# Performance work log

Hardware: AMD Instinct MI355X
Metric: run time of the kernel (lower is better)

Reference implementation:

```python
import jax, jax.numpy as jnp
from jax import lax
import numpy as np

D_MODEL = 1024
BATCH = 16
SEQ = 4096
DEPTH = 1
DEC_BATCH = 8
DEC_SEQ = 64
PAST_LEN = 2048

CHUNK = 64
Q_BLOCK = 128
N_MEM = 256
FOX_HEADS = 8
FOX_HEAD_DIM = 64
FOX_WIDTH = FOX_HEADS * FOX_HEAD_DIM
MLA_HEADS = 8
MLA_NOPE_DIM = 64
MLA_ROPE_DIM = 32
MLA_V_DIM = 64
MLA_WIDTH = MLA_HEADS * MLA_V_DIM
MLA_Q_RANK = 384
MLA_KV_RANK = 256
MIX_WIDTH = FOX_WIDTH + MLA_WIDTH
MEM_HEADS = 4
MEM_HEAD_DIM = 128
MEM_WIDTH = MEM_HEADS * MEM_HEAD_DIM
D_FF = -(-8 * D_MODEL // (3 * 256)) * 256
ROPE_THETA = 10000.0
RMS_EPS = 1e-6
FORGET_BIAS_INIT = 3.0
FOX_SCALE = FOX_HEAD_DIM ** -0.5
MLA_SCALE = (MLA_NOPE_DIM + MLA_ROPE_DIM) ** -0.5
MEM_SCALE = MEM_HEAD_DIM ** -0.5
IN_SPLITS = (FOX_WIDTH, FOX_WIDTH, FOX_WIDTH, FOX_HEADS, MLA_Q_RANK, MLA_KV_RANK, MLA_ROPE_DIM)
IN_WIDTH = 3 * FOX_WIDTH + FOX_HEADS + MLA_Q_RANK + MLA_KV_RANK + MLA_ROPE_DIM


def rms_norm(x, g):
    xf = x.astype(jnp.float32)
    y = xf * lax.rsqrt(jnp.mean(xf * xf, axis=-1, keepdims=True) + RMS_EPS)
    return (y * g.astype(jnp.float32)).astype(x.dtype)


def rope_tables(pos):
    half = MLA_ROPE_DIM // 2
    inv = ROPE_THETA ** (-jnp.arange(half, dtype=jnp.float32) / half)
    ang = pos.astype(jnp.float32)[:, None] * inv[None, :]
    return jnp.cos(ang), jnp.sin(ang)


def apply_rope(x, cos, sin):
    xf = x.astype(jnp.float32)
    x1, x2 = jnp.split(xf, 2, axis=-1)
    return jnp.concatenate([x1 * cos - x2 * sin, x2 * cos + x1 * sin], axis=-1).astype(x.dtype)


def attend(q, k, v, q_pos, k_pos, scale, unit, q_bias=None, k_bias=None):
    s = jnp.einsum("bqhd,bkhd->bhqk", q, k).astype(jnp.float32) * scale
    if q_bias is not None:
        s = s + jnp.swapaxes(q_bias, 1, 2)[..., :, None] - jnp.swapaxes(k_bias, 1, 2)[..., None, :]
    visible = (k_pos[None, :] // unit) <= (q_pos[:, None] // unit)
    s = jnp.where(visible, s, -jnp.inf)
    p = jax.nn.softmax(s, axis=-1).astype(v.dtype)
    return jnp.einsum("bhqk,bkhd->bqhd", p, v)


def attend_blocks(q, k, v, q_pos, k_pos, scale, unit, q_bias=None, k_bias=None):
    B, T, H, dk = q.shape
    nb = T // Q_BLOCK
    qb = jnp.swapaxes(q.reshape(B, nb, Q_BLOCK, H, dk), 0, 1)
    pb = q_pos.reshape(nb, Q_BLOCK)
    if q_bias is None:
        out = lax.map(lambda a: attend(a[0], k, v, a[1], k_pos, scale, unit), (qb, pb))
    else:
        bb = jnp.swapaxes(q_bias.reshape(B, nb, Q_BLOCK, H), 0, 1)
        out = lax.map(lambda a: attend(a[0], k, v, a[1], k_pos, scale, unit, a[2], k_bias), (qb, pb, bb))
    return jnp.swapaxes(out, 0, 1).reshape(B, T, H, v.shape[-1])


def project_mixers(h, pos, w_in, b_f, g_cq, w_uq, g_ckv):
    B, T, _ = h.shape
    z = h @ w_in
    offs = np.cumsum(IN_SPLITS)[:-1].tolist()
    q_f, k_f, v_f, f_logit, c_q, c_kv, k_r = jnp.split(z, offs, axis=-1)
    fox_q = q_f.reshape(B, T, FOX_HEADS, FOX_HEAD_DIM)
    fox_k = k_f.reshape(B, T, FOX_HEADS, FOX_HEAD_DIM)
    fox_v = v_f.reshape(B, T, FOX_HEADS, FOX_HEAD_DIM)
    logf = jax.nn.log_sigmoid((f_logit + b_f).astype(jnp.float32))
    cos, sin = rope_tables(pos)
    q_m = (rms_norm(c_q, g_cq) @ w_uq).reshape(B, T, MLA_HEADS, MLA_NOPE_DIM + MLA_ROPE_DIM)
    q_nope, q_rope = jnp.split(q_m, [MLA_NOPE_DIM], axis=-1)
    mla_q = jnp.concatenate([q_nope, apply_rope(q_rope, cos[:, None, :], sin[:, None, :])], axis=-1)
    ckv = rms_norm(c_kv, g_ckv)
    kr = apply_rope(k_r, cos, sin)
    return fox_q, fox_k, fox_v, logf, mla_q, ckv, kr


def mla_keys_values(ckv, kr, w_ukv):
    B, S, _ = ckv.shape
    kv = (ckv @ w_ukv).reshape(B, S, MLA_HEADS, MLA_NOPE_DIM + MLA_V_DIM)
    k_nope, v = jnp.split(kv, [MLA_NOPE_DIM], axis=-1)
    k = jnp.concatenate([k_nope, jnp.broadcast_to(kr[:, :, None, :], (B, S, MLA_HEADS, MLA_ROPE_DIM))], axis=-1)
    return k, v


def memory_kv(mem, g_mem_src, w_mk, w_mv):
    B, M, _ = mem.shape
    m = rms_norm(mem, g_mem_src)
    return ((m @ w_mk).reshape(B, M, MEM_HEADS, MEM_HEAD_DIM),
            (m @ w_mv).reshape(B, M, MEM_HEADS, MEM_HEAD_DIM))


def trunk_layer(x, pos, mem_k, mem_v, past, w):
    (g_mix, w_in, b_f, g_cq, w_uq, g_ckv, w_ukv, g_fox_out, g_mla_out, w_o,
     g_mem, w_mq, w_mo, g_ffn, w_gate, w_up, w_down) = w
    B, T, _ = x.shape
    h = rms_norm(x, g_mix)
    fox_q, fox_k, fox_v, logf, mla_q, ckv, kr = project_mixers(h, pos, w_in, b_f, g_cq, w_uq, g_ckv)
    if past is None:
        cum = jnp.cumsum(logf, axis=1)
        fox_o = attend_blocks(fox_q, fox_k, fox_v, pos, pos, FOX_SCALE, 1, cum, cum)
        mk, mv = mla_keys_values(ckv, kr, w_ukv)
        mla_o = attend_blocks(mla_q, mk, mv, pos, pos, MLA_SCALE, CHUNK)
    else:
        c_fk, c_fv, c_lf, c_ckv, c_kr = past
        P = c_fk.shape[1]
        k_pos = jnp.arange(P + T, dtype=jnp.int32)
        cum = jnp.cumsum(jnp.concatenate([c_lf.astype(jnp.float32), logf], axis=1), axis=1)
        fox_o = attend(fox_q, jnp.concatenate([c_fk, fox_k], axis=1), jnp.concatenate([c_fv, fox_v], axis=1),
                       pos, k_pos, FOX_SCALE, 1, cum[:, P:], cum)
        mk, mv = mla_keys_values(jnp.concatenate([c_ckv, ckv], axis=1), jnp.concatenate([c_kr, kr], axis=1), w_ukv)
        mla_o = attend(mla_q, mk, mv, pos, k_pos, MLA_SCALE, CHUNK)
    mixed = jnp.concatenate([rms_norm(fox_o.reshape(B, T, FOX_WIDTH), g_fox_out),
                             rms_norm(mla_o.reshape(B, T, MLA_WIDTH), g_mla_out)], axis=-1)
    x = x + mixed @ w_o
    q = (rms_norm(x, g_mem) @ w_mq).reshape(B, T, MEM_HEADS, MEM_HEAD_DIM)
    s = jnp.einsum("bqhd,bmhd->bhqm", q, mem_k).astype(jnp.float32) * MEM_SCALE
    p = jax.nn.softmax(s, axis=-1).astype(mem_v.dtype)
    o = jnp.einsum("bhqm,bmhd->bqhd", p, mem_v).reshape(B, T, MEM_WIDTH)
    x = x + o @ w_mo
    hf = rms_norm(x, g_ffn)
    x = x + (jax.nn.silu(hf @ w_gate) * (hf @ w_up)) @ w_down
    return x, (fox_k, fox_v, logf, ckv, kr)


def setup_inputs(seed: int = 0) -> dict:
    key = jax.random.key(seed)
    ks = iter(jax.random.split(key, 40))
    f32 = jnp.float32

    def nrm(shape, scale=1.0):
        return jax.random.normal(next(ks), shape, f32) * scale

    def gain(n):
        return 1.0 + nrm((DEPTH, n), 0.02)

    L = DEPTH
    return {
        "x_prompt": nrm((BATCH, SEQ, D_MODEL)),
        "x_sample": nrm((DEC_BATCH, DEC_SEQ, D_MODEL)),
        "mem_prompt": nrm((BATCH, N_MEM, D_MODEL)),
        "cache_fox_k": nrm((L, DEC_BATCH, PAST_LEN, FOX_HEADS, FOX_HEAD_DIM)),
        "cache_fox_v": nrm((L, DEC_BATCH, PAST_LEN, FOX_HEADS, FOX_HEAD_DIM)),
        "cache_fox_logf": jax.nn.log_sigmoid(FORGET_BIAS_INIT + nrm((L, DEC_BATCH, PAST_LEN, FOX_HEADS))),
        "cache_mla_ckv": nrm((L, DEC_BATCH, PAST_LEN, MLA_KV_RANK)),
        "cache_mla_kr": nrm((L, DEC_BATCH, PAST_LEN, MLA_ROPE_DIM)),
        "cache_mem_k": nrm((L, DEC_BATCH, N_MEM, MEM_HEADS, MEM_HEAD_DIM)),
        "cache_mem_v": nrm((L, DEC_BATCH, N_MEM, MEM_HEADS, MEM_HEAD_DIM)),
        "g_mix": gain(D_MODEL),
        "w_in": nrm((L, D_MODEL, IN_WIDTH), D_MODEL ** -0.5),
        "b_f": FORGET_BIAS_INIT + nrm((L, FOX_HEADS), 0.1),
        "g_cq": gain(MLA_Q_RANK),
        "w_uq": nrm((L, MLA_Q_RANK, MLA_HEADS * (MLA_NOPE_DIM + MLA_ROPE_DIM)), MLA_Q_RANK ** -0.5),
        "g_ckv": gain(MLA_KV_RANK),
        "w_ukv": nrm((L, MLA_KV_RANK, MLA_HEADS * (MLA_NOPE_DIM + MLA_V_DIM)), MLA_KV_RANK ** -0.5),
        "g_fox_out": gain(FOX_WIDTH),
        "g_mla_out": gain(MLA_WIDTH),
        "w_o": nrm((L, MIX_WIDTH, D_MODEL), MIX_WIDTH ** -0.5),
        "g_mem_src": gain(D_MODEL),
        "w_mk": nrm((L, D_MODEL, MEM_WIDTH), D_MODEL ** -0.5),
        "w_mv": nrm((L, D_MODEL, MEM_WIDTH), D_MODEL ** -0.5),
        "g_mem": gain(D_MODEL),
        "w_mq": nrm((L, D_MODEL, MEM_WIDTH), D_MODEL ** -0.5),
        "w_mo": nrm((L, MEM_WIDTH, D_MODEL), MEM_WIDTH ** -0.5),
        "g_ffn": gain(D_MODEL),
        "w_gate": nrm((L, D_MODEL, D_FF), D_MODEL ** -0.5),
        "w_up": nrm((L, D_MODEL, D_FF), D_MODEL ** -0.5),
        "w_down": nrm((L, D_FF, D_MODEL), D_FF ** -0.5),
        "g_final": 1.0 + nrm((D_MODEL,), 0.02),
    }


def reference(x_prompt, x_sample, mem_prompt, cache_fox_k, cache_fox_v, cache_fox_logf,
              cache_mla_ckv, cache_mla_kr, cache_mem_k, cache_mem_v,
              g_mix, w_in, b_f, g_cq, w_uq, g_ckv, w_ukv, g_fox_out, g_mla_out, w_o,
              g_mem_src, w_mk, w_mv, g_mem, w_mq, w_mo, g_ffn, w_gate, w_up, w_down, g_final):
    t_p = x_prompt.shape[1]
    t_s = x_sample.shape[1]
    past_len = cache_fox_k.shape[2]
    pos_p = jnp.arange(t_p, dtype=jnp.int32)
    pos_s = past_len + jnp.arange(t_s, dtype=jnp.int32)
    xp, xs = x_prompt, x_sample
    rows_p, rows_s, mem_p = [], [], []
    for l in range(DEPTH):
        w = (g_mix[l], w_in[l], b_f[l], g_cq[l], w_uq[l], g_ckv[l], w_ukv[l], g_fox_out[l], g_mla_out[l], w_o[l],
             g_mem[l], w_mq[l], w_mo[l], g_ffn[l], w_gate[l], w_up[l], w_down[l])
        mk_p, mv_p = memory_kv(mem_prompt, g_mem_src[l], w_mk[l], w_mv[l])
        xp, rp = trunk_layer(xp, pos_p, mk_p, mv_p, None, w)
        past = (cache_fox_k[l], cache_fox_v[l], cache_fox_logf[l], cache_mla_ckv[l], cache_mla_kr[l])
        xs, rs = trunk_layer(xs, pos_s, cache_mem_k[l], cache_mem_v[l], past, w)
        rows_p.append(rp)
        rows_s.append(rs)
        mem_p.append((mk_p, mv_p))
    y_prompt = rms_norm(xp, g_final)
    y_sample = rms_norm(xs, g_final)
    p_fox_k = jnp.stack([r[0] for r in rows_p])
    p_fox_v = jnp.stack([r[1] for r in rows_p])
    p_fox_logf = jnp.stack([r[2] for r in rows_p])
    p_mla_ckv = jnp.stack([r[3] for r in rows_p])
    p_mla_kr = jnp.stack([r[4] for r in rows_p])
    p_mem_k = jnp.stack([m[0] for m in mem_p])
    p_mem_v = jnp.stack([m[1] for m in mem_p])
    s_fox_k = jnp.stack([r[0] for r in rows_s])
    s_fox_v = jnp.stack([r[1] for r in rows_s])
    s_fox_logf = jnp.stack([r[2] for r in rows_s])
    s_mla_ckv = jnp.stack([r[3] for r in rows_s])
    s_mla_kr = jnp.stack([r[4] for r in rows_s])
    return (y_prompt, y_sample, p_fox_k, p_fox_v, p_fox_logf, p_mla_ckv, p_mla_kr, p_mem_k, p_mem_v,
            s_fox_k, s_fox_v, s_fox_logf, s_mla_ckv, s_mla_kr)
```

## Files before the change

kernel.hip:

```cpp
#include <hip/hip_runtime.h>
#include <hip/hip_cooperative_groups.h>
#include <cstdio>
#include <cstdint>
namespace cg = cooperative_groups;
namespace pg8 {
#define PG8_LAS __attribute__((address_space(3)))
typedef unsigned short bf16_t;
typedef short bf16x8 __attribute__((ext_vector_type(8)));
typedef float f32x4 __attribute__((ext_vector_type(4)));
typedef unsigned u32x4 __attribute__((ext_vector_type(4)));
constexpr int BM = 256, BK = 64, HALF = 128, HTB = HALF * BK * 2  , STAGE_BYTES = 8 * HTB, NXCD = 8, WGM = 8;

__host__ __device__ __forceinline__ int lds_byte(int r, int c) { const int st = (r >> 4) * 2 + (c >> 5), rr = r & 15, cc = c & 31, ob = rr * 64 + cc * 2; return st * 1024 + (ob ^ (((ob >> 9) & 1) << 5)); }
__host__ __device__ __forceinline__ void stage_rc(int b, int& R, int& C) { const int st = b / 1024, sb = b % 1024, swz = sb ^ (((sb >> 9) & 1) << 5); R = (st >> 1) * 16 + swz / 64; C = (st & 1) * 32 + (swz % 64) / 2; }
__host__ __device__ __forceinline__ int perm32(int rho) { const int n = rho >> 4, i = rho & 15; return 8 * (i >> 2) + 4 * n + (i & 3); }

struct Unit { int pm, pn; };
struct Gemm { const bf16_t* A; const bf16_t* Bt; int M, N, K; };

struct StaticOrder {
    int nM, nN, nwg, G, c;
    __host__ __device__ void init(int M, int N, int G_, int c_) { nM = M / BM; nN = N / BM; nwg = nM * nN; G = G_; c = c_; }
    __host__ __device__ bool next(int i, Unit& u) const {
        const long L = (long)i * G + c; if (L >= nwg) return false;
// ... 133 lines not shown
typedef float f32x2 __attribute__((ext_vector_type(2)));
typedef float f32x16 __attribute__((ext_vector_type(16)));
typedef unsigned u32x4 __attribute__((ext_vector_type(4)));
typedef unsigned u32x2 __attribute__((ext_vector_type(2)));
typedef __bf16 bf16x2_t __attribute__((ext_vector_type(2)));

constexpr int MP = 65536, MS = 512, MT = MP + MS, PAST = 2048, SKV = 2112, KVR = MP + 8 * SKV;
constexpr float EPS = 1e-6f, LOG2E = 1.4426950408889634f;
constexpr float QS_FOX = 0.125f * LOG2E, QS_MLA = 0.10206207261596575f * LOG2E, QS_MEM = 0.08838834764831845f * LOG2E;
constexpr int NTHR = 512;

constexpr size_t OFF_Y = 0;
constexpr size_t OFF_P_FOX_K = (size_t)MT * 1024;
constexpr size_t OFF_P_FOX_V = OFF_P_FOX_K + (size_t)MP * 512;
constexpr size_t OFF_P_LOGF = OFF_P_FOX_V + (size_t)MP * 512;
constexpr size_t OFF_P_CKV = OFF_P_LOGF + (size_t)MP * 8;
constexpr size_t OFF_P_KR = OFF_P_CKV + (size_t)MP * 256;
constexpr size_t OFF_P_MEM_K = OFF_P_KR + (size_t)MP * 32;
constexpr size_t OFF_P_MEM_V = OFF_P_MEM_K + (size_t)4096 * 512;
constexpr size_t OFF_S_FOX_K = OFF_P_MEM_V + (size_t)4096 * 512;
constexpr size_t OFF_S_FOX_V = OFF_S_FOX_K + (size_t)MS * 512;
constexpr size_t OFF_S_LOGF = OFF_S_FOX_V + (size_t)MS * 512;
constexpr size_t OFF_S_CKV = OFF_S_LOGF + (size_t)MS * 8;
constexpr size_t OFF_S_KR = OFF_S_CKV + (size_t)MS * 256;
constexpr size_t OUT_TOTAL = OFF_S_KR + (size_t)MS * 32;
static_assert(OUT_TOTAL == 159010816ull, "d_out map");

constexpr size_t MiB = 1u << 20;
constexpr size_t WS_W_IN = 0, WS_W_UQ = 5 * MiB, WS_W_UKV = 6 * MiB, WS_W_O = 7 * MiB, WS_W_MKV = 9 * MiB, WS_W_MQ = 11 * MiB, WS_W_MO = 12 * MiB,
                 WS_W_GU = 13 * MiB, WS_W_D = 24 * MiB, WS_ROPE = 30 * MiB, WS_SSQ = 31 * MiB, WS_CUM = 33 * MiB, WS_MEMK = 36 * MiB, WS_MEMV = 42 * MiB,
                 WS_MN = 48 * MiB, WS_XN = 56 * MiB  , WS_D = 185 * MiB;
constexpr size_t WS_ZS = WS_D, WS_QF = 282 * MiB, WS_KF = 347 * MiB, WS_VF = 428 * MiB, WS_CQR = 509 * MiB, WS_CKVB = 558 * MiB, WS_KRB = 599 * MiB,
                 WS_MQ = 605 * MiB, WS_MKN = 702 * MiB, WS_MV = 783 * MiB, WS_END = 864 * MiB;
constexpr size_t WS_XB = WS_D, WS_CQ = 314 * MiB, WS_CO = 379 * MiB, WS_H = 444 * MiB;
static_assert(WS_H + (size_t)MT * 2816 * 2 <= WS_END, "H overlay");
static_assert(WS_ZS + (size_t)MT * 384 * 4 <= WS_QF && WS_QF + (size_t)MT * 512 * 2 <= WS_KF && WS_KF + (size_t)KVR * 512 * 2 <= WS_VF && WS_VF + (size_t)KVR * 512 * 2 <= WS_CQR, "map1");
static_assert(WS_CQR + (size_t)MT * 384 * 2 <= WS_CKVB && WS_CKVB + (size_t)KVR * 256 * 2 <= WS_KRB && WS_KRB + (size_t)KVR * 32 * 2 <= WS_MQ && WS_MQ + (size_t)MT * 768 * 2 <= WS_MKN, "map2");
static_assert(WS_MKN + (size_t)KVR * 512 * 2 <= WS_MV && WS_MV + (size_t)KVR * 512 * 2 <= WS_END && WS_XN + (size_t)MT * 1024 * 2 <= WS_D, "map3");
static_assert(WS_XB + (size_t)MT * 1024 * 2 <= WS_CQ && WS_CQ + (size_t)MT * 512 * 2 <= WS_CO && WS_CO + (size_t)MT * 512 * 2 <= WS_H, "map4");

struct Params { const float* in[31]; float* out; unsigned char* ws; int ph_lo, ph_hi; };

__device__ __forceinline__ unsigned pk2(float lo, float hi) { f32x2 v = {lo, hi}; bf16x2_t b = __builtin_convertvector(v, bf16x2_t); return __builtin_bit_cast(unsigned, b); }
__device__ __forceinline__ u32x2 pk4(f32x4 v) { return (u32x2){pk2(v[0], v[1]), pk2(v[2], v[3])}; }
__device__ __forceinline__ float dot4(f32x4 v) { return (v[0] * v[0] + v[1] * v[1]) + (v[2] * v[2] + v[3] * v[3]); }
__device__ __forceinline__ float wave_sum(float v) {
#pragma unroll
    for (int o = 1; o < 64; o <<= 1) v += __shfl_xor(v, o);
    return v;
}
__device__ __forceinline__ int kvrow(int r) { return r < MP ? r : MP + ((r - MP) >> 6) * SKV + PAST + ((r - MP) & 63); }
__device__ __forceinline__ int rowpos(int r) { return r < MP ? (r & 4095) : PAST + ((r - MP) & 63); }
#define LDS_WAIT() asm volatile("s_waitcnt lgkmcnt(0)" ::: "memory")

__constant__ double ROPE_INV[16] = {1.0, 0.5623413251903491, 0.31622776601683794, 0.1778279410038923, 0.1, 0.05623413251903491, 0.031622776601683794, 0.01778279410038923,
                                    0.01, 0.005623413251903491, 0.0031622776601683794, 0.001778279410038923, 0.001, 0.0005623413251903491, 0.00031622776601683794, 0.0001778279410038923};

#define EPI_ARGS const pg8::f32x4 (&acc)[2][2][4][2], const pg8::Unit& u, int wr, int wc, int fr, int fq
#define FOR_AI_M _Pragma("unroll") for (int ai = 0; ai < 2; ++ai) _Pragma("unroll") for (int m = 0; m < 4; ++m)
#define FOR_BJ_N _Pragma("unroll") for (int bj = 0; bj < 2; ++bj) _Pragma("unroll") for (int n = 0; n < 2; ++n)

struct Epi1 {
    static constexpr bool PERM = false, AFTER_DRAIN = false;
    bf16_t *QF, *KF, *VF, *CQR; float *ZS, *SSQQ, *out;
    __device__ __forceinline__ void operator()(EPI_ARGS) const {
        const int pn = u.pn, row0 = u.pm * 256 + wr * 64 + fr, cw = wc * 32 + 4 * fq; const bool samp = u.pm >= 256;
// ... 206 lines not shown
                    const bf16x8 vf = __builtin_shufflevector(lo, hh, 0, 1, 2, 3, 4, 5, 6, 7);
                    o[db] = __builtin_amdgcn_mfma_f32_32x32x16_bf16(vf, pf[st], o[db], 0, 0, 0);
                }
        }
        if (t + 1 < NT) ATT_STORE(buf ^ 1);
        __syncthreads();
    }
    if (wact) {
        const float lt = lrun + __shfl_xor(lrun, 32), inv = 1.0f / lt;
        bf16_t* op = d.O + (size_t)(wid * 32 + r32) * d.ldo + 4 * hi;
#pragma unroll
        for (int db = 0; db < VSUB; ++db)
#pragma unroll
            for (int g = 0; g < 4; ++g) { const f32x4 v = (f32x4){o[db][4 * g], o[db][4 * g + 1], o[db][4 * g + 2], o[db][4 * g + 3]} * inv; *(u32x2*)(op + db * 32 + 8 * g) = pk4(v); }
    }
#undef ATT_LOAD
#undef ATT_STORE
}

__device__ __forceinline__ void transpose_item(const float* __restrict__ W, int ldw, int srccol0, int nvalid, const float* __restrict__ gk,
                                               bf16_t* WT, int K, int dstrow0, int k0, LAS float* scr, int lane) {
#pragma unroll 8
    for (int i = 0; i < 32; ++i) { const int kk = 2 * i + (lane >> 5), n = lane & 31; float v = 0.f;
        if (n < nvalid) { v = W[(size_t)(k0 + kk) * ldw + srccol0 + n]; if (gk) v *= gk[k0 + kk]; }
        scr[kk * 33 + n] = v; }
    LDS_WAIT();
    const int c = lane & 7;
#pragma unroll
    for (int j = 0; j < 4; ++j) { const int n = (lane >> 3) + 8 * j; const LAS float* s = scr + (8 * c) * 33 + n;
        u32x4 o; o.x = pk2(s[0 * 33], s[1 * 33]); o.y = pk2(s[2 * 33], s[3 * 33]); o.z = pk2(s[4 * 33], s[5 * 33]); o.w = pk2(s[6 * 33], s[7 * 33]);
        *(u32x4*)(WT + (size_t)(dstrow0 + n) * K + k0 + 8 * c) = o; }
    LDS_WAIT();
}
__device__ __forceinline__ void rms_row_to_bf16(const float* xrow, const float* g, bf16_t* orow, int lane) {
    f32x4 v[4]; float s = 0.f;
#pragma unroll
    for (int j = 0; j < 4; ++j) { v[j] = ((const f32x4*)xrow)[lane + 64 * j]; s += dot4(v[j]); }
    const float rstd = rsqrtf(wave_sum(s) * (1.0f / 1024.0f) + EPS);
#pragma unroll
    for (int j = 0; j < 4; ++j) { const f32x4 gg = ((const f32x4*)g)[lane + 64 * j]; ((u32x2*)orow)[lane + 64 * j] = pk4(v[j] * rstd * gg); }
}
__device__ __forceinline__ void cvt_rows(const float* src, bf16_t* dst, int nrows, int W8, int rpg, int drow0, int dstride, size_t gtid, size_t gthreads) {
    const size_t total = (size_t)nrows * W8;
    for (size_t idx = gtid; idx < total; idx += gthreads) {
        const int row = (int)(idx / W8), c8 = (int)(idx % W8), drow = drow0 + (row / rpg) * dstride + (row % rpg);
        const f32x4 a = *(const f32x4*)(src + idx * 8), b = *(const f32x4*)(src + idx * 8 + 4);
        *(u32x4*)(dst + ((size_t)drow * W8 + c8) * 8) = (u32x4){pk2(a[0], a[1]), pk2(a[2], a[3]), pk2(b[0], b[1]), pk2(b[2], b[3])};
    }
}

constexpr int LDS_BYTES = 135168;
__global__ void __launch_bounds__(NTHR, 2) fwd_kernel(Params P) {
    extern __shared__ __attribute__((aligned(16))) unsigned char lds_raw[];
    LAS unsigned char* lds = (LAS unsigned char*)lds_raw;
    cg::grid_group grid = cg::this_grid();
    const int wid = __builtin_amdgcn_readfirstlane(threadIdx.x >> 6);
    const int G = gridDim.x, bx = blockIdx.x;
#define FRESH_TID() int tid_ = threadIdx.x; asm volatile("" : "+v"(tid_)); const int tid = tid_, lane = tid & 63; (void)lane; const size_t gtid = (size_t)bx * NTHR + tid; (void)gtid
    const int vcu = (G % 8 == 0) ? (bx % 8) * (G / 8) + bx / 8 : bx;
    const int gw = bx * 8 + wid, NGW = G * 8;
    const size_t gthreads = (size_t)G * NTHR;
    unsigned char* ws = P.ws; float* out = P.out;
    bf16_t *W_IN = (bf16_t*)(ws + WS_W_IN), *W_UQ = (bf16_t*)(ws + WS_W_UQ), *W_UKV = (bf16_t*)(ws + WS_W_UKV), *W_O = (bf16_t*)(ws + WS_W_O), *W_MKV = (bf16_t*)(ws + WS_W_MKV),
           *W_MQ = (bf16_t*)(ws + WS_W_MQ), *W_MO = (bf16_t*)(ws + WS_W_MO), *W_GU = (bf16_t*)(ws + WS_W_GU), *W_D = (bf16_t*)(ws + WS_W_D);
    float *COS = (float*)(ws + WS_ROPE), *SIN = COS + 4096 * 16;
    float *SSQQ = (float*)(ws + WS_SSQ), *SSQ1 = SSQQ + MT, *SSQ2 = SSQ1 + MT, *SSQ3 = SSQ2 + MT;
    float* CUM = (float*)(ws + WS_CUM);
    bf16_t *MEMK = (bf16_t*)(ws + WS_MEMK), *MEMV = (bf16_t*)(ws + WS_MEMV), *MN = (bf16_t*)(ws + WS_MN), *XN = (bf16_t*)(ws + WS_XN), *ATT = XN;
    float* ZS = (float*)(ws + WS_ZS);
    bf16_t *QF = (bf16_t*)(ws + WS_QF), *KF = (bf16_t*)(ws + WS_KF), *VF = (bf16_t*)(ws + WS_VF), *CQR = (bf16_t*)(ws + WS_CQR), *CKVB = (bf16_t*)(ws + WS_CKVB), *KRB = (bf16_t*)(ws + WS_KRB),
           *MQ = (bf16_t*)(ws + WS_MQ), *MKN = (bf16_t*)(ws + WS_MKN), *MV = (bf16_t*)(ws + WS_MV);
    bf16_t *XB = (bf16_t*)(ws + WS_XB), *CQ = (bf16_t*)(ws + WS_CQ), *CO = (bf16_t*)(ws + WS_CO), *HB = (bf16_t*)(ws + WS_H);
    const int lo = P.ph_lo, hi_ph = P.ph_hi;
#ifndef PHASE_MASK
#define PHASE_MASK 0x1fff
#endif
#define IN(k) (((PHASE_MASK >> (k)) & 1) && lo <= (k) && (k) < hi_ph)
#define SEAM(k) do { if (IN(k) && IN((k) + 1)) grid.sync(); } while (0)

    if (IN(0)) {
        FRESH_TID();
        for (size_t i = gtid; i < (size_t)4 * MT; i += gthreads) SSQQ[i] = 0.f;
        for (size_t i = gtid; i < (size_t)4096 * 16; i += gthreads) {
            const int pos = (int)(i >> 4), j = (int)(i & 15); const double a = (double)pos * ROPE_INV[j] * 0.15915494309189535; const float fr_ = (float)(a - floor(a));
            COS[i] = __builtin_amdgcn_cosf(fr_); SIN[i] = __builtin_amdgcn_sinf(fr_);
        }
        {
            LAS float* scr = (LAS float*)(lds + wid * 16384);
            constexpr int I1 = 16 * 72, I2 = 6 * 24, I3 = 4 * 32, I4 = 16 * 32, I5 = 16 * 32, I6 = 16 * 16, I7 = 8 * 32, I8 = 16 * 176, I9 = 44 * 32;
            constexpr int NIT = I1 + I2 + I3 + I4 + I5 + I6 + I7 + I8 + I9;
            for (int it = gw; it < NIT; it += NGW) {
                int r = it;
                if (r < I1) { const int kb = r / 72, nb = r % 72, n0 = nb * 32; int src, nv;
                    if (n0 < 1536) { src = n0; nv = 32; } else if (n0 < 2208) { src = n0 + 8; nv = 32; } else if (n0 == 2208) { src = 1536; nv = 8; } else { src = 0; nv = 0; }
                    transpose_item(P.in[11], 2216, src, nv, nullptr, W_IN, 1024, n0, kb * 64, scr, lane); continue; } r -= I1;
                if (r < I2) { const int kb = r / 24, nb = r % 24; transpose_item(P.in[14], 768, nb * 32, 32, P.in[13], W_UQ, 384, nb * 32, kb * 64, scr, lane); continue; } r -= I2;
                if (r < I3) { const int kb = r / 32, nb = r % 32; transpose_item(P.in[16], 1024, nb * 32, 32, nullptr, W_UKV, 256, nb * 32, kb * 64, scr, lane); continue; } r -= I3;
                if (r < I4) { const int kb = r / 32, nb = r % 32; transpose_item(P.in[19], 1024, nb * 32, 32, nullptr, W_O, 1024, nb * 32, kb * 64, scr, lane); continue; } r -= I4;
                if (r < I5) { const int kb = r / 32, nb = r % 32; transpose_item(nb < 16 ? P.in[21] : P.in[22], 512, (nb & 15) * 32, 32, nullptr, W_MKV, 1024, nb * 32, kb * 64, scr, lane); continue; } r -= I5;
                if (r < I6) { const int kb = r / 16, nb = r % 16; transpose_item(P.in[24], 512, nb * 32, 32, P.in[23], W_MQ, 1024, nb * 32, kb * 64, scr, lane); continue; } r -= I6;
                if (r < I7) { const int kb = r / 32, nb = r % 32; transpose_item(P.in[25], 1024, nb * 32, 32, nullptr, W_MO, 512, nb * 32, kb * 64, scr, lane); continue; } r -= I7;
                if (r < I8) { const int kb = r / 176, nb = r % 176, tile = nb >> 3, j = nb & 7;
                    transpose_item(j < 4 ? P.in[27] : P.in[28], 2816, tile * 128 + (j & 3) * 32, 32, P.in[26], W_GU, 1024, nb * 32, kb * 64, scr, lane); continue; } r -= I8;
                { const int kb = r / 32, nb = r % 32; transpose_item(P.in[29], 1024, nb * 32, 32, nullptr, W_D, 2816, nb * 32, kb * 64, scr, lane); }
            }
        }
        for (int m = gw; m < MT; m += NGW) rms_row_to_bf16(m < MP ? P.in[0] + (size_t)m * 1024 : P.in[1] + (size_t)(m - MP) * 1024, P.in[10], XN + (size_t)m * 1024, lane);
        for (int m = gw; m < 4096; m += NGW) rms_row_to_bf16(P.in[2] + (size_t)m * 1024, P.in[20], MN + (size_t)m * 1024, lane);
        cvt_rows(P.in[3], KF, 16384, 64, 2048, MP, SKV, gtid, gthreads);
        cvt_rows(P.in[4], VF, 16384, 64, 2048, MP, SKV, gtid, gthreads);
        cvt_rows(P.in[6], CKVB, 16384, 32, 2048, MP, SKV, gtid, gthreads);
        cvt_rows(P.in[7], KRB, 16384, 4, 2048, MP, SKV, gtid, gthreads);
        cvt_rows(P.in[8], MEMK, 2048, 64, 2048, 4096, 0, gtid, gthreads);
        cvt_rows(P.in[9], MEMV, 2048, 64, 2048, 4096, 0, gtid, gthreads);
    }
    SEAM(0);
    if (IN(1)) {
        { pg8::Gemm g{XN, W_IN, MT, 2304, 1024}; pg8::StaticOrder S; S.init(MT, 2304, G, bx); Epi1 E{QF, KF, VF, CQR, ZS, SSQQ, out};
          pg8::gemm_phase<Epi1, pg8::StaticOrder, true, true>(lds, g, S, E); }
        { pg8::Gemm g{MN, W_MKV, 4096, 1024, 1024}; pg8::StaticOrder S; S.init(4096, 1024, G, (bx + 64) % G); EpiM E{MEMK, MEMV, out};
          pg8::gemm_phase<EpiM, pg8::StaticOrder, true, true>(lds, g, S, E); }
    }
    SEAM(1);
    if (IN(2)) {
        FRESH_TID();
        for (int r = gw; r < MT; r += NGW) {
            const float* z = ZS + (size_t)r * 384; const bool samp = r >= MP; const int orow = samp ? r - MP : r, kr = kvrow(r);
            const f32x4 v = *(const f32x4*)(z + 4 * lane); const float rstd = rsqrtf(wave_sum(dot4(v)) * (1.0f / 256.0f) + EPS);
            const f32x4 ov = v * rstd * *(const f32x4*)(P.in[15] + 4 * lane);
            *(f32x4*)(out + (samp ? OFF_S_CKV : OFF_P_CKV) + (size_t)orow * 256 + 4 * lane) = ov;
            *(u32x2*)(CKVB + (size_t)kr * 256 + 4 * lane) = pk4(ov);
            if (lane < 16) { const float x1 = z[256 + lane], x2 = z[272 + lane]; const int pos = rowpos(r); const float c = COS[pos * 16 + lane], s = SIN[pos * 16 + lane];
                const float o1 = x1 * c - x2 * s, o2 = x2 * c + x1 * s; float* po = out + (samp ? OFF_S_KR : OFF_P_KR) + (size_t)orow * 32;
                po[lane] = o1; po[lane + 16] = o2; bf16_t* pb = KRB + (size_t)kr * 32; pb[lane] = (bf16_t)(pk2(o1, 0.f) & 0xffffu); pb[lane + 16] = (bf16_t)(pk2(o2, 0.f) & 0xffffu); }
            if (lane < 8) { const float f = z[288 + lane] + P.in[12][lane]; const float lf = fminf(f, 0.f) - log1pf(__expf(-fabsf(f)));
                out[(samp ? OFF_S_LOGF : OFF_P_LOGF) + (size_t)orow * 8 + lane] = lf; }
        }
    }
    SEAM(2);
    if (IN(3)) {
        FRESH_TID();
        for (int job = bx; job < 24; job += G) {
            LAS float* TS = (LAS float*)lds; const bool samp = job >= 16; const int sb = job - 16, nthr = samp ? 264 : 512;
            const float* src; if (!samp) src = out + OFF_P_LOGF + ((size_t)job * 4096 + tid * 8) * 8; else if (tid < 256) src = P.in[5] + ((size_t)sb * 2048 + tid * 8) * 8; else src = out + OFF_S_LOGF + ((size_t)sb * 64 + (tid - 256) * 8) * 8;
            float s[8];
#pragma unroll
            for (int k = 0; k < 8; ++k) s[k] = 0.f;
            if (tid < nthr) {
#pragma unroll
                for (int r = 0; r < 8; ++r) { const f32x4 a = *(const f32x4*)(src + r * 8), b = *(const f32x4*)(src + r * 8 + 4);
                    s[0] += a[0]; s[1] += a[1]; s[2] += a[2]; s[3] += a[3]; s[4] += b[0]; s[5] += b[1]; s[6] += b[2]; s[7] += b[3]; }
            }
#pragma unroll
            for (int k = 0; k < 8; ++k) TS[tid * 8 + k] = s[k];
            __syncthreads();
            { float part = 0.f, loc[8];
#pragma unroll
                for (int k = 0; k < 8; ++k) { loc[k] = part; part += TS[(lane * 8 + k) * 8 + wid]; }
                float inc = part;
#pragma unroll
                for (int o = 1; o < 64; o <<= 1) { const float t = __shfl_up(inc, o); if (lane >= o) inc += t; }
                const float exc = inc - part;
#pragma unroll
                for (int k = 0; k < 8; ++k) TS[(lane * 8 + k) * 8 + wid] = exc + loc[k]; }
            __syncthreads();
            if (tid < nthr) {
#pragma unroll
                for (int k = 0; k < 8; ++k) s[k] = TS[tid * 8 + k];
                float* dst = CUM + ((size_t)(samp ? MP + sb * SKV : job * 4096) + tid * 8) * 8;
// ... 2 lines not shown
                    s[0] += a[0]; s[1] += a[1]; s[2] += a[2]; s[3] += a[3]; s[4] += b[0]; s[5] += b[1]; s[6] += b[2]; s[7] += b[3];
                    *(f32x4*)(dst + r * 8) = (f32x4){s[0], s[1], s[2], s[3]} * LOG2E; *(f32x4*)(dst + r * 8 + 4) = (f32x4){s[4], s[5], s[6], s[7]} * LOG2E; }
            }
            __syncthreads();
        }
        { pg8::Gemm g{CQR, W_UQ, MT, 768, 384}; pg8::StaticOrder S; S.init(MT, 768, G, bx); EpiScale E{MQ, 768, SSQQ, 1.0f / 384.0f, QS_MLA};
          pg8::gemm_phase<EpiScale, pg8::StaticOrder, true, true>(lds, g, S, E); }
        { pg8::Gemm g{CKVB, W_UKV, KVR, 1024, 256}; pg8::StaticOrder S; S.init(KVR, 1024, G, bx); Epi3 E{MKN, MV};
          pg8::gemm_phase<Epi3, pg8::StaticOrder, true, true>(lds, g, S, E); }
    }
    SEAM(3);
    if (IN(4)) {
        for (int uu = vcu; uu < 4224; uu += G) {
            AttnUnit d; bool mla; d.ROPE = COS;
            if (uu < 4096) {
                mla = uu >= 2048; const int u2 = uu & 2047, i = u2 >> 8, c = u2 & 255, bh = c >> 1, b = bh >> 3, h = bh & 7, qb = 2 * i + ((i & 1) ^ (c & 1));
                const size_t seq0 = (size_t)b * 4096, q0 = seq0 + qb * 256;
                d.nrows = 256; d.qpos0 = qb * 256; d.NT = (qb + 1) * 4;
                if (!mla) { d.Q = QF + q0 * 512 + h * 64; d.ldq = 512; d.K = KF + seq0 * 512 + h * 64; d.ldk = 512; d.K2 = nullptr; d.V = VF + seq0 * 512 + h * 64; d.ldv = 512; d.CK = CUM + seq0 * 8 + h; d.O = ATT + q0 * 1024 + h * 64; d.ldo = 1024; }
                else { d.Q = MQ + q0 * 768 + h * 96; d.ldq = 768; d.K = MKN + seq0 * 512 + h * 64; d.ldk = 512; d.K2 = KRB + seq0 * 32; d.V = MV + seq0 * 512 + h * 64; d.ldv = 512; d.CK = nullptr; d.O = ATT + q0 * 1024 + 512 + h * 64; d.ldo = 1024; }
            } else {
                const int u2 = uu - 4096; mla = u2 >= 64; const int sb = (u2 & 63) >> 3, h = u2 & 7;
                const size_t seq0 = (size_t)MP + (size_t)sb * SKV, q0 = (size_t)MP + sb * 64;
                d.nrows = 64; d.qpos0 = PAST; d.NT = 33;
                if (!mla) { d.Q = QF + q0 * 512 + h * 64; d.ldq = 512; d.K = KF + seq0 * 512 + h * 64; d.ldk = 512; d.K2 = nullptr; d.V = VF + seq0 * 512 + h * 64; d.ldv = 512; d.CK = CUM + seq0 * 8 + h; d.O = ATT + q0 * 1024 + h * 64; d.ldo = 1024; }
                else { d.Q = MQ + q0 * 768 + h * 96; d.ldq = 768; d.K = MKN + seq0 * 512 + h * 64; d.ldk = 512; d.K2 = KRB + seq0 * 32; d.V = MV + seq0 * 512 + h * 64; d.ldv = 512; d.CK = nullptr; d.O = ATT + q0 * 1024 + 512 + h * 64; d.ldo = 1024; }
            }
            if (!mla) attn_unit<64, 64, 0>(d, lds); else attn_unit<96, 64, 1>(d, lds);
        }
    }
    SEAM(4);
    if (IN(5)) {
        FRESH_TID();
        for (int r = gw; r < MT; r += NGW) {
            bf16_t* a = ATT + (size_t)r * 1024;
#pragma unroll
            for (int grp = 0; grp < 2; ++grp) {
                const u32x4 w = *(const u32x4*)(a + grp * 512 + lane * 8); float x[8];
#pragma unroll
                for (int k = 0; k < 4; ++k) { x[2 * k] = __uint_as_float(w[k] << 16); x[2 * k + 1] = __uint_as_float(w[k] & 0xffff0000u); }
                float ss = 0.f;
#pragma unroll
                for (int k = 0; k < 8; ++k) ss += x[k] * x[k];
                const float rstd = rsqrtf(wave_sum(ss) * (1.0f / 512.0f) + EPS); const float* g = P.in[17 + grp] + lane * 8;
                const f32x4 g0 = *(const f32x4*)g, g1 = *(const f32x4*)(g + 4);
                *(u32x4*)(a + grp * 512 + lane * 8) = (u32x4){pk2(x[0] * rstd * g0[0], x[1] * rstd * g0[1]), pk2(x[2] * rstd * g0[2], x[3] * rstd * g0[3]),
                                                              pk2(x[4] * rstd * g1[0], x[5] * rstd * g1[1]), pk2(x[6] * rstd * g1[2], x[7] * rstd * g1[3])};
            }
        }
    }
    SEAM(5);
    if (IN(6)) {
        pg8::Gemm g{ATT, W_O, MT, 1024, 1024}; pg8::StaticOrder S; S.init(MT, 1024, G, bx); EpiRes<true> E{P.in[0], P.in[1], out, XB, SSQ1};
        pg8::gemm_phase<EpiRes<true>, pg8::StaticOrder, true, true>(lds, g, S, E);
    }
    SEAM(6);
    if (IN(7)) {
        pg8::Gemm g{XB, W_MQ, MT, 512, 1024}; pg8::StaticOrder S; S.init(MT, 512, G, bx); EpiScale E{CQ, 512, SSQ1, 1.0f / 1024.0f, QS_MEM};
        pg8::gemm_phase<EpiScale, pg8::StaticOrder, true, true>(lds, g, S, E);
    }
    SEAM(7);
    if (IN(8)) {
        for (int uu = vcu; uu < 1024 + 32; uu += G) {
            AttnUnit d; d.ROPE = nullptr; d.K2 = nullptr; d.CK = nullptr; d.qpos0 = 0; d.NT = 4; d.ldq = 512; d.ldk = 512; d.ldv = 512; d.ldo = 512;
            if (uu < 1024) { const int rb = uu >> 2, h = uu & 3, b = rb >> 4; const size_t q0 = (size_t)rb * 256;
                d.nrows = 256; d.Q = CQ + q0 * 512 + h * 128; d.O = CO + q0 * 512 + h * 128; d.K = MEMK + (size_t)b * 256 * 512 + h * 128; d.V = MEMV + (size_t)b * 256 * 512 + h * 128; }
            else { const int u2 = uu - 1024, sb = u2 >> 2, h = u2 & 3; const size_t q0 = (size_t)MP + sb * 64;
                d.nrows = 64; d.Q = CQ + q0 * 512 + h * 128; d.O = CO + q0 * 512 + h * 128; d.K = MEMK + (size_t)(16 + sb) * 256 * 512 + h * 128; d.V = MEMV + (size_t)(16 + sb) * 256 * 512 + h * 128; }
            attn_unit<128, 128, 2>(d, lds);
        }
    }
    SEAM(8);
    if (IN(9)) {
        pg8::Gemm g{CO, W_MO, MT, 1024, 512}; pg8::StaticOrder S; S.init(MT, 1024, G, bx); EpiRes<true> E{out, out + (size_t)MP * 1024, out, XB, SSQ2};
        pg8::gemm_phase<EpiRes<true>, pg8::StaticOrder, true, true>(lds, g, S, E);
    }
    SEAM(9);
    if (IN(10)) {
        pg8::Gemm g{XB, W_GU, MT, 5632, 1024}; pg8::StaticOrder S; S.init(MT, 5632, G, bx); EpiGLU E{HB, SSQ2};
        pg8::gemm_phase<EpiGLU, pg8::StaticOrder, true, true>(lds, g, S, E);
    }
    SEAM(10);
    if (IN(11)) {
        pg8::Gemm g{HB, W_D, MT, 1024, 2816}; pg8::StaticOrder S; S.init(MT, 1024, G, bx); EpiRes<false> E{out, out + (size_t)MP * 1024, out, nullptr, SSQ3};
        pg8::gemm_phase<EpiRes<false>, pg8::StaticOrder, true, true>(lds, g, S, E);
    }
    SEAM(11);
    if (IN(12)) {
        FRESH_TID();
        for (int r = gw; r < MT; r += NGW) {
            float* y = out + (size_t)r * 1024; const float rstd = rsqrtf(SSQ3[r] * (1.0f / 1024.0f) + EPS);
#pragma unroll
            for (int j = 0; j < 4; ++j) { const f32x4 v = ((const f32x4*)y)[lane + 64 * j], gg = ((const f32x4*)P.in[30])[lane + 64 * j]; ((f32x4*)y)[lane + 64 * j] = v * rstd * gg; }
        }
    }
#undef IN
#undef SEAM
}

#ifndef N_LAUNCH_SPLIT
#define N_LAUNCH_SPLIT 0
#endif
extern "C" void kernel_launch(void* const* d_in, const int* in_sizes, int n_in, void* d_out, int out_size, void* d_ws, size_t ws_size, hipStream_t stream) {
    static int grid = 0;
    if (grid == 0) {
        if (n_in != 31 || (size_t)out_size != OUT_TOTAL || ws_size < WS_END) { fprintf(stderr, "kernel_launch: unexpected shapes: n_in %d out %d ws %zu\n", n_in, out_size, ws_size); grid = -1; return; }
        int dev = 0, cus = 0, per_cu = 0;
        hipGetDevice(&dev); hipDeviceGetAttribute(&cus, hipDeviceAttributeMultiprocessorCount, dev);
        if (hipFuncSetAttribute((const void*)fwd_kernel, hipFuncAttributeMaxDynamicSharedMemorySize, LDS_BYTES) != hipSuccess) { fprintf(stderr, "kernel_launch: hipFuncSetAttribute failed\n"); grid = -1; return; }
        if (hipOccupancyMaxActiveBlocksPerMultiprocessor(&per_cu, (const void*)fwd_kernel, NTHR, LDS_BYTES) != hipSuccess || per_cu < 1) { fprintf(stderr, "kernel_launch: occupancy query says %d\n", per_cu); per_cu = 1; }
        (void)hipGetLastError();
        grid = cus * (per_cu > 1 ? 1 : per_cu);
        fprintf(stderr, "kernel_launch: grid %d (cus %d, per_cu %d)\n", grid, cus, per_cu);
    }
    if (grid < 0) return;
    Params p{};
    for (int i = 0; i < 31; ++i) p.in[i] = (const float*)d_in[i];
    p.out = (float*)d_out; p.ws = (unsigned char*)d_ws;
#if N_LAUNCH_SPLIT
    for (int ph = 0; ph < 13; ++ph) { p.ph_lo = ph; p.ph_hi = ph + 1; hipLaunchKernelGGL(fwd_kernel, dim3(grid), dim3(NTHR), LDS_BYTES, stream, p); }
#else
    p.ph_lo = 0; p.ph_hi = 13;
    void* args[] = {&p};
    hipError_t e = hipLaunchCooperativeKernel((const void*)fwd_kernel, dim3(grid), dim3(NTHR), args, LDS_BYTES, stream);
    if (e != hipSuccess) fprintf(stderr, "kernel_launch: cooperative launch failed: %s (grid %d)\n", hipGetErrorString(e), grid);
#endif
}
```

Measured before the change: 4.143 ms.

## Replace grid.sync with hierarchical per-XCD atomic barrier and batch row-norm loops

Swaps cooperative-groups grid.sync at phase seams for a custom two-level barrier. Blocks first count within their XCD, and one leader per XCD then joins a top-level counter, which aims to cut cross-die atomic traffic and barrier latency. Control words are zeroed by a memset before each launch. It also makes each wave process four rows at a time in the RMSNorm, MLA latent and final-norm phases, so more independent loads and reductions are in flight. The barrier adds spin timeouts and fence-correctness risk, and the wider row batches raise register pressure.

```diff
diff --git a/kernel.hip b/kernel.hip
--- a/kernel.hip
+++ b/kernel.hip
@@ -189,6 +189,7 @@
                  WS_MN = 48 * MiB, WS_XN = 56 * MiB  , WS_D = 185 * MiB;
 constexpr size_t WS_ZS = WS_D, WS_QF = 282 * MiB, WS_KF = 347 * MiB, WS_VF = 428 * MiB, WS_CQR = 509 * MiB, WS_CKVB = 558 * MiB, WS_KRB = 599 * MiB,
                  WS_MQ = 605 * MiB, WS_MKN = 702 * MiB, WS_MV = 783 * MiB, WS_END = 864 * MiB;
+constexpr size_t WS_CTL = 32 * MiB + 512 * 1024, CTL_BYTES = 16384;
 constexpr size_t WS_XB = WS_D, WS_CQ = 314 * MiB, WS_CO = 379 * MiB, WS_H = 444 * MiB;
 static_assert(WS_H + (size_t)MT * 2816 * 2 <= WS_END, "H overlay");
 static_assert(WS_ZS + (size_t)MT * 384 * 4 <= WS_QF && WS_QF + (size_t)MT * 512 * 2 <= WS_KF && WS_KF + (size_t)KVR * 512 * 2 <= WS_VF && WS_VF + (size_t)KVR * 512 * 2 <= WS_CQR, "map1");
@@ -461,13 +462,16 @@
         *(u32x4*)(WT + (size_t)(dstrow0 + n) * K + k0 + 8 * c) = o; }
     LDS_WAIT();
 }
-__device__ __forceinline__ void rms_row_to_bf16(const float* xrow, const float* g, bf16_t* orow, int lane) {
-    f32x4 v[4]; float s = 0.f;
-#pragma unroll
-    for (int j = 0; j < 4; ++j) { v[j] = ((const f32x4*)xrow)[lane + 64 * j]; s += dot4(v[j]); }
-    const float rstd = rsqrtf(wave_sum(s) * (1.0f / 1024.0f) + EPS);
-#pragma unroll
-    for (int j = 0; j < 4; ++j) { const f32x4 gg = ((const f32x4*)g)[lane + 64 * j]; ((u32x2*)orow)[lane + 64 * j] = pk4(v[j] * rstd * gg); }
+__device__ __forceinline__ void rms_rows4_to_bf16(const float* xrow, const float* g, bf16_t* orow, int lane) {
+    f32x4 v[16]; float s[4];
+#pragma unroll
+    for (int j = 0; j < 16; ++j) v[j] = ((const f32x4*)xrow)[lane + 64 * j];
+#pragma unroll
+    for (int k = 0; k < 4; ++k) { s[k] = (dot4(v[4 * k]) + dot4(v[4 * k + 1])) + (dot4(v[4 * k + 2]) + dot4(v[4 * k + 3])); }
+#pragma unroll
+    for (int k = 0; k < 4; ++k) s[k] = rsqrtf(wave_sum(s[k]) * (1.0f / 1024.0f) + EPS);
+#pragma unroll
+    for (int j = 0; j < 16; ++j) { const f32x4 gg = ((const f32x4*)g)[lane + 64 * (j & 3)]; ((u32x2*)orow)[lane + 64 * j] = pk4(v[j] * s[j >> 2] * gg); }
 }
 __device__ __forceinline__ void cvt_rows(const float* src, bf16_t* dst, int nrows, int W8, int rpg, int drow0, int dstride, size_t gtid, size_t gthreads) {
     const size_t total = (size_t)nrows * W8;
@@ -478,11 +482,82 @@
     }
 }
 
+#define XB_TMO      128
+#define XB_XCNT(j)  (256  + 64 * (j))
+#define XB_XSUB(j)  (1280 + 64 * (j))
+#define XB_XGEN(j)  (2304 + 64 * (j))
+#define XB_TOP      3328
+#define XB_TOPGEN   3392
+#define XCD_BAR_WORDS 3456
+#define XB_SPIN_CAP (1u << 18)
+
+__device__ __forceinline__ unsigned xb_ld(unsigned* p)              { return __hip_atomic_load(p, __ATOMIC_RELAXED, __HIP_MEMORY_SCOPE_AGENT); }
+__device__ __forceinline__ unsigned xb_add(unsigned* p, unsigned v) { return __hip_atomic_fetch_add(p, v, __ATOMIC_RELAXED, __HIP_MEMORY_SCOPE_AGENT); }
+__device__ __forceinline__ unsigned xb_xcc_id() { return (unsigned)__builtin_amdgcn_s_getreg((3 << 11) | 20) & 0xFu; }
+#define XB_SPIN(cond, bar) do { unsigned _sp = 0; while (cond) { __builtin_amdgcn_s_sleep(1); \
+    if ((++_sp & 255u) == 0u) { if (xb_ld(&(bar)[XB_TMO])) break; if (_sp > XB_SPIN_CAP) { atomicAdd(&(bar)[XB_TMO], 1u); break; } } } } while (0)
+
+struct XcdBarrier {
+    unsigned* bar; unsigned x;
+    volatile LAS unsigned* st;
+};
+
+__device__ __forceinline__ XcdBarrier xcd_barrier_post(unsigned* bar, volatile LAS unsigned* st) {
+    XcdBarrier b; b.bar = bar; b.x = xb_xcc_id(); b.st = st;
+    if (threadIdx.x == 0) (void)xb_add(&bar[XB_XCNT(b.x)], 1u);
+    return b;
+}
+__device__ __forceinline__ void xcd_barrier_complete(unsigned* bar, unsigned x, unsigned& nloc, unsigned& nx) {
+    const unsigned G = gridDim.x * gridDim.y * gridDim.z;
+    unsigned sum, cnt, mine, sp = 0u;
+    for (;;) {
+        sum = 0u; cnt = 0u; mine = 0u;
+#pragma unroll
+        for (unsigned j = 0; j < 16; ++j) { const unsigned c = xb_ld(&bar[XB_XCNT(j)]); sum += c; cnt += (c > 0u) ? 1u : 0u; mine = (j == x) ? c : mine; }
+        if (sum == G) break;
+        __builtin_amdgcn_s_sleep(1);
+        if ((++sp & 255u) == 0u) { if (xb_ld(&bar[XB_TMO])) break; if (sp > XB_SPIN_CAP) { atomicAdd(&bar[XB_TMO], 1u); break; } }
+    }
+    nloc = mine > 0u ? mine : 1u; nx = cnt > 0u ? cnt : 1u;
+}
+
+__device__ __forceinline__ void xcd_barrier(const XcdBarrier& b) {
+    asm volatile("s_waitcnt vmcnt(0)" ::: "memory");
+    __syncthreads();
+    if (threadIdx.x == 0) {
+        unsigned* bar = b.bar;
+        __builtin_amdgcn_s_waitcnt(0);
+        unsigned nloc = b.st[0], nx = b.st[1];
+        if (nloc == 0u) { xcd_barrier_complete(bar, b.x, nloc, nx); b.st[0] = nloc; b.st[1] = nx; }
+        const unsigned old = xb_add(&bar[XB_XSUB(b.x)], 1u);
+        const unsigned gen = old / nloc;
+        if (old + 1u == (gen + 1u) * nloc) {
+            __builtin_amdgcn_fence(__ATOMIC_RELEASE, "agent");
+            asm volatile("s_waitcnt vmcnt(0)" ::: "memory");
+            const unsigned og = xb_add(&bar[XB_TOP], 1u);
+            const unsigned tg = og / nx;
+            if (og + 1u == (tg + 1u) * nx) xb_add(&bar[XB_TOPGEN], 1u);
+            else XB_SPIN(xb_ld(&bar[XB_TOPGEN]) == tg, bar);
+            __builtin_amdgcn_fence(__ATOMIC_ACQUIRE, "agent");
+            xb_add(&bar[XB_XGEN(b.x)], 1u);
+            asm volatile("s_waitcnt vmcnt(0)" ::: "memory");
+        } else {
+            XB_SPIN(xb_ld(&bar[XB_XGEN(b.x)]) == gen, bar);
+            __builtin_amdgcn_fence(__ATOMIC_ACQUIRE, "agent");
+            asm volatile("s_waitcnt vmcnt(0)" ::: "memory");
+        }
+    }
+    __syncthreads();
+}
+
 constexpr int LDS_BYTES = 135168;
 __global__ void __launch_bounds__(NTHR, 2) fwd_kernel(Params P) {
     extern __shared__ __attribute__((aligned(16))) unsigned char lds_raw[];
     LAS unsigned char* lds = (LAS unsigned char*)lds_raw;
     cg::grid_group grid = cg::this_grid();
+    if (threadIdx.x < 64) ((LAS unsigned*)(lds + 131072))[threadIdx.x] = 0u;
+    __syncthreads();
+    XcdBarrier xbar = xcd_barrier_post((unsigned*)(P.ws + WS_CTL), (volatile LAS unsigned*)(lds + 131072) + 8);
     const int wid = __builtin_amdgcn_readfirstlane(threadIdx.x >> 6);
     const int G = gridDim.x, bx = blockIdx.x;
 #define FRESH_TID() int tid_ = threadIdx.x; asm volatile("" : "+v"(tid_)); const int tid = tid_, lane = tid & 63; (void)lane; const size_t gtid = (size_t)bx * NTHR + tid; (void)gtid
@@ -505,7 +580,7 @@
 #define PHASE_MASK 0x1fff
 #endif
 #define IN(k) (((PHASE_MASK >> (k)) & 1) && lo <= (k) && (k) < hi_ph)
-#define SEAM(k) do { if (IN(k) && IN((k) + 1)) grid.sync(); } while (0)
+#define SEAM(k) do { if (IN(k) && IN((k) + 1)) { if (P.ph_lo < 0) grid.sync(); else xcd_barrier(xbar); } } while (0)
 
     if (IN(0)) {
         FRESH_TID();
@@ -534,8 +609,8 @@
                 { const int kb = r / 32, nb = r % 32; transpose_item(P.in[29], 1024, nb * 32, 32, nullptr, W_D, 2816, nb * 32, kb * 64, scr, lane); }
             }
         }
-        for (int m = gw; m < MT; m += NGW) rms_row_to_bf16(m < MP ? P.in[0] + (size_t)m * 1024 : P.in[1] + (size_t)(m - MP) * 1024, P.in[10], XN + (size_t)m * 1024, lane);
-        for (int m = gw; m < 4096; m += NGW) rms_row_to_bf16(P.in[2] + (size_t)m * 1024, P.in[20], MN + (size_t)m * 1024, lane);
+        for (int m = gw * 4; m < MT; m += NGW * 4) rms_rows4_to_bf16(m < MP ? P.in[0] + (size_t)m * 1024 : P.in[1] + (size_t)(m - MP) * 1024, P.in[10], XN + (size_t)m * 1024, lane);
+        for (int m = gw * 4; m < 4096; m += NGW * 4) rms_rows4_to_bf16(P.in[2] + (size_t)m * 1024, P.in[20], MN + (size_t)m * 1024, lane);
         cvt_rows(P.in[3], KF, 16384, 64, 2048, MP, SKV, gtid, gthreads);
         cvt_rows(P.in[4], VF, 16384, 64, 2048, MP, SKV, gtid, gthreads);
         cvt_rows(P.in[6], CKVB, 16384, 32, 2048, MP, SKV, gtid, gthreads);
@@ -553,17 +628,27 @@
     SEAM(1);
     if (IN(2)) {
         FRESH_TID();
-        for (int r = gw; r < MT; r += NGW) {
-            const float* z = ZS + (size_t)r * 384; const bool samp = r >= MP; const int orow = samp ? r - MP : r, kr = kvrow(r);
-            const f32x4 v = *(const f32x4*)(z + 4 * lane); const float rstd = rsqrtf(wave_sum(dot4(v)) * (1.0f / 256.0f) + EPS);
-            const f32x4 ov = v * rstd * *(const f32x4*)(P.in[15] + 4 * lane);
-            *(f32x4*)(out + (samp ? OFF_S_CKV : OFF_P_CKV) + (size_t)orow * 256 + 4 * lane) = ov;
-            *(u32x2*)(CKVB + (size_t)kr * 256 + 4 * lane) = pk4(ov);
-            if (lane < 16) { const float x1 = z[256 + lane], x2 = z[272 + lane]; const int pos = rowpos(r); const float c = COS[pos * 16 + lane], s = SIN[pos * 16 + lane];
-                const float o1 = x1 * c - x2 * s, o2 = x2 * c + x1 * s; float* po = out + (samp ? OFF_S_KR : OFF_P_KR) + (size_t)orow * 32;
-                po[lane] = o1; po[lane + 16] = o2; bf16_t* pb = KRB + (size_t)kr * 32; pb[lane] = (bf16_t)(pk2(o1, 0.f) & 0xffffu); pb[lane + 16] = (bf16_t)(pk2(o2, 0.f) & 0xffffu); }
-            if (lane < 8) { const float f = z[288 + lane] + P.in[12][lane]; const float lf = fminf(f, 0.f) - log1pf(__expf(-fabsf(f)));
-                out[(samp ? OFF_S_LOGF : OFF_P_LOGF) + (size_t)orow * 8 + lane] = lf; }
+        for (int r0 = gw * 4; r0 < MT; r0 += NGW * 4) {
+            f32x4 v[4]; float x1[4], x2[4], fz[4];
+#pragma unroll
+            for (int k = 0; k < 4; ++k) { const float* z = ZS + (size_t)(r0 + k) * 384; v[k] = *(const f32x4*)(z + 4 * lane); x1[k] = 0.f; x2[k] = 0.f; fz[k] = 0.f;
+                if (lane < 16) { x1[k] = z[256 + lane]; x2[k] = z[272 + lane]; } if (lane < 8) fz[k] = z[288 + lane]; }
+            const f32x4 gkv = *(const f32x4*)(P.in[15] + 4 * lane); const float bf = (lane < 8) ? P.in[12][lane] : 0.f;
+            float rs[4];
+#pragma unroll
+            for (int k = 0; k < 4; ++k) rs[k] = dot4(v[k]);
+#pragma unroll
+            for (int k = 0; k < 4; ++k) rs[k] = rsqrtf(wave_sum(rs[k]) * (1.0f / 256.0f) + EPS);
+#pragma unroll
+            for (int k = 0; k < 4; ++k) { const int r = r0 + k; const bool samp = r >= MP; const int orow = samp ? r - MP : r, kr = kvrow(r);
+                const f32x4 ov = v[k] * rs[k] * gkv;
+                *(f32x4*)(out + (samp ? OFF_S_CKV : OFF_P_CKV) + (size_t)orow * 256 + 4 * lane) = ov;
+                *(u32x2*)(CKVB + (size_t)kr * 256 + 4 * lane) = pk4(ov);
+                if (lane < 16) { const int pos = rowpos(r); const float c = COS[pos * 16 + lane], sn = SIN[pos * 16 + lane];
+                    const float o1 = x1[k] * c - x2[k] * sn, o2 = x2[k] * c + x1[k] * sn; float* po = out + (samp ? OFF_S_KR : OFF_P_KR) + (size_t)orow * 32;
+                    po[lane] = o1; po[lane + 16] = o2; bf16_t* pb = KRB + (size_t)kr * 32; pb[lane] = (bf16_t)(pk2(o1, 0.f) & 0xffffu); pb[lane + 16] = (bf16_t)(pk2(o2, 0.f) & 0xffffu); }
+                if (lane < 8) { const float f = fz[k] + bf; const float lf = fminf(f, 0.f) - log1pf(__expf(-fabsf(f)));
+                    out[(samp ? OFF_S_LOGF : OFF_P_LOGF) + (size_t)orow * 8 + lane] = lf; } }
         }
     }
     SEAM(2);
@@ -632,21 +717,24 @@
     SEAM(4);
     if (IN(5)) {
         FRESH_TID();
-        for (int r = gw; r < MT; r += NGW) {
-            bf16_t* a = ATT + (size_t)r * 1024;
-#pragma unroll
-            for (int grp = 0; grp < 2; ++grp) {
-                const u32x4 w = *(const u32x4*)(a + grp * 512 + lane * 8); float x[8];
-#pragma unroll
-                for (int k = 0; k < 4; ++k) { x[2 * k] = __uint_as_float(w[k] << 16); x[2 * k + 1] = __uint_as_float(w[k] & 0xffff0000u); }
-                float ss = 0.f;
-#pragma unroll
-                for (int k = 0; k < 8; ++k) ss += x[k] * x[k];
-                const float rstd = rsqrtf(wave_sum(ss) * (1.0f / 512.0f) + EPS); const float* g = P.in[17 + grp] + lane * 8;
-                const f32x4 g0 = *(const f32x4*)g, g1 = *(const f32x4*)(g + 4);
-                *(u32x4*)(a + grp * 512 + lane * 8) = (u32x4){pk2(x[0] * rstd * g0[0], x[1] * rstd * g0[1]), pk2(x[2] * rstd * g0[2], x[3] * rstd * g0[3]),
-                                                              pk2(x[4] * rstd * g1[0], x[5] * rstd * g1[1]), pk2(x[6] * rstd * g1[2], x[7] * rstd * g1[3])};
-            }
+        for (int r0 = gw * 4; r0 < MT; r0 += NGW * 4) {
+            bf16_t* a = ATT + (size_t)r0 * 1024; u32x4 w[8];
+#pragma unroll
+            for (int q = 0; q < 8; ++q) w[q] = *(const u32x4*)(a + (q >> 1) * 1024 + (q & 1) * 512 + lane * 8);
+            float ss[8];
+#pragma unroll
+            for (int q = 0; q < 8; ++q) { float t = 0.f;
+#pragma unroll
+                for (int k = 0; k < 4; ++k) { const float xl = __uint_as_float(w[q][k] << 16), xh = __uint_as_float(w[q][k] & 0xffff0000u); t += xl * xl + xh * xh; }
+                ss[q] = t; }
+#pragma unroll
+            for (int q = 0; q < 8; ++q) ss[q] = rsqrtf(wave_sum(ss[q]) * (1.0f / 512.0f) + EPS);
+#pragma unroll
+            for (int q = 0; q < 8; ++q) { const float* g = P.in[17 + (q & 1)] + lane * 8; const f32x4 g0 = *(const f32x4*)g, g1 = *(const f32x4*)(g + 4); const float rstd = ss[q]; float x[8];
+#pragma unroll
+                for (int k = 0; k < 4; ++k) { x[2 * k] = __uint_as_float(w[q][k] << 16); x[2 * k + 1] = __uint_as_float(w[q][k] & 0xffff0000u); }
+                *(u32x4*)(a + (q >> 1) * 1024 + (q & 1) * 512 + lane * 8) = (u32x4){pk2(x[0] * rstd * g0[0], x[1] * rstd * g0[1]), pk2(x[2] * rstd * g0[2], x[3] * rstd * g0[3]),
+                                                                                    pk2(x[4] * rstd * g1[0], x[5] * rstd * g1[1]), pk2(x[6] * rstd * g1[2], x[7] * rstd * g1[3])}; }
         }
     }
     SEAM(5);
@@ -688,10 +776,14 @@
     SEAM(11);
     if (IN(12)) {
         FRESH_TID();
-        for (int r = gw; r < MT; r += NGW) {
-            float* y = out + (size_t)r * 1024; const float rstd = rsqrtf(SSQ3[r] * (1.0f / 1024.0f) + EPS);
-#pragma unroll
-            for (int j = 0; j < 4; ++j) { const f32x4 v = ((const f32x4*)y)[lane + 64 * j], gg = ((const f32x4*)P.in[30])[lane + 64 * j]; ((f32x4*)y)[lane + 64 * j] = v * rstd * gg; }
+        for (int r0 = gw * 4; r0 < MT; r0 += NGW * 4) {
+            float* y = out + (size_t)r0 * 1024; f32x4 v[16]; float rstd[4];
+#pragma unroll
+            for (int j = 0; j < 16; ++j) v[j] = ((const f32x4*)y)[lane + 64 * j];
+#pragma unroll
+            for (int k = 0; k < 4; ++k) rstd[k] = rsqrtf(SSQ3[r0 + k] * (1.0f / 1024.0f) + EPS);
+#pragma unroll
+            for (int j = 0; j < 16; ++j) { const f32x4 gg = ((const f32x4*)P.in[30])[lane + 64 * (j & 3)]; ((f32x4*)y)[lane + 64 * j] = v[j] * rstd[j >> 2] * gg; }
         }
     }
 #undef IN
@@ -721,6 +813,7 @@
     for (int ph = 0; ph < 13; ++ph) { p.ph_lo = ph; p.ph_hi = ph + 1; hipLaunchKernelGGL(fwd_kernel, dim3(grid), dim3(NTHR), LDS_BYTES, stream, p); }
 #else
     p.ph_lo = 0; p.ph_hi = 13;
+    if (hipMemsetAsync((char*)d_ws + WS_CTL, 0, CTL_BYTES, stream) != hipSuccess) { fprintf(stderr, "kernel_launch: memset failed\n"); return; }
     void* args[] = {&p};
     hipError_t e = hipLaunchCooperativeKernel((const void*)fwd_kernel, dim3(grid), dim3(NTHR), args, LDS_BYTES, stream);
     if (e != hipSuccess) fprintf(stderr, "kernel_launch: cooperative launch failed: %s (grid %d)\n", hipGetErrorString(e), grid);
```

After: 3.944 ms. -4.8%, faster.
